# Performance work log

Measured on AMD Instinct MI355X. Metric: run time of the kernel, lower is better.

## Reference

```python
"""Hybrid autoregressive decoder trunk with parallel head groups in every layer (Hymba-style).

Each layer: RMSNorm -> one combined input projection whose columns are split among four
causal token-mixer head groups (Conformer conv module, DeepSeek-V3 multi-head latent
attention, multi-scale causal pooling, chunked gMLP spatial gating). Each group's output is
RMSNorm'd, the groups are concatenated and sent through one output projection, then added
to the residual. A pre-normed dense squared-ReLU MLP follows. One final RMSNorm.

Inputs:  x (BATCH, SEQ, D_MODEL) float32, positions (BATCH, SEQ) int32, per-layer weights
         stacked on a leading DEPTH axis.
Output:  (BATCH, SEQ, D_MODEL).
"""
import jax, jax.numpy as jnp
from jax import lax

D_MODEL = 1024
BATCH = 8
SEQ = 4096
DEPTH = 4

N_GROUPS = 4
GROUP_WIDTH = D_MODEL // N_GROUPS
D_MIX = N_GROUPS * GROUP_WIDTH
CONV_KERNEL = 31
MLA_HEADS = 4
MLA_NOPE = 64
MLA_ROPE = 32
MLA_V = GROUP_WIDTH // MLA_HEADS
MLA_Q_RANK = 192
MLA_KV_RANK = 128
ROPE_BASE = 10000.0
ATTN_BLOCK = 128
POOL_WINDOWS = (2, 4, 8, 16)
POOL_CH = GROUP_WIDTH // len(POOL_WINDOWS)
GMLP_HEADS = 4
GMLP_HEAD_DIM = GROUP_WIDTH // GMLP_HEADS
GMLP_CHUNK = 128
D_FF = 4 * D_MODEL
NORM_EPS = 1e-6

D_CONV_IN = 2 * GROUP_WIDTH
D_MLA_IN = MLA_Q_RANK + MLA_KV_RANK + MLA_ROPE
D_POOL_IN = GROUP_WIDTH
D_GMLP_IN = 2 * GROUP_WIDTH
D_IN = D_CONV_IN + D_MLA_IN + D_POOL_IN + D_GMLP_IN


def rms_norm(x, g):
    xf = x.astype(jnp.float32)
    y = xf * lax.rsqrt(jnp.mean(xf * xf, axis=-1, keepdims=True) + NORM_EPS)
    return (y * g.astype(jnp.float32)).astype(x.dtype)


def layer_norm(x, g, b):
    xf = x.astype(jnp.float32)
    mu = jnp.mean(xf, axis=-1, keepdims=True)
    var = jnp.mean(jnp.square(xf - mu), axis=-1, keepdims=True)
    y = (xf - mu) * lax.rsqrt(var + NORM_EPS)
    return (y * g.astype(jnp.float32) + b.astype(jnp.float32)).astype(x.dtype)


def rope_tables(positions):
    inv_freq = ROPE_BASE ** (-jnp.arange(0, MLA_ROPE, 2, dtype=jnp.float32) / MLA_ROPE)
    ang = positions.astype(jnp.float32)[..., None] * inv_freq
    return jnp.cos(ang), jnp.sin(ang)


def apply_rope(x, cos, sin):
    xf = x.astype(jnp.float32)
    x1, x2 = jnp.split(xf, 2, axis=-1)
    return jnp.concatenate([x1 * cos - x2 * sin, x2 * cos + x1 * sin], axis=-1).astype(x.dtype)


def conv_module(z, dw_w, dw_b, ln_g, ln_b, pw_w):
    a, g = jnp.split(z, 2, axis=-1)
    y = a * jax.nn.sigmoid(g)
    y = lax.conv_general_dilated(
        y, dw_w[:, None, :], window_strides=(1,), padding=[(CONV_KERNEL - 1, 0)],
        dimension_numbers=('NWC', 'WIO', 'NWC'), feature_group_count=GROUP_WIDTH) + dw_b
    y = jax.nn.silu(layer_norm(y, ln_g, ln_b))
    return y @ pw_w


def causal_block_attention(q, k, v):
    b, s, h, dk = q.shape
    n_blk = s // ATTN_BLOCK
    scale = dk ** -0.5
    q_blocks = q.reshape(b, n_blk, ATTN_BLOCK, h, dk).transpose(1, 0, 2, 3, 4)
    key_pos = jnp.arange(s)

    def attend(args):
        q_blk, blk = args
        scores = jnp.einsum('bqhd,bkhd->bhqk', q_blk, k).astype(jnp.float32) * scale
        query_pos = blk * ATTN_BLOCK + jnp.arange(ATTN_BLOCK)
        mask = key_pos[None, :] <= query_pos[:, None]
        probs = jax.nn.softmax(jnp.where(mask, scores, -jnp.inf), axis=-1).astype(v.dtype)
        return jnp.einsum('bhqk,bkhd->bqhd', probs, v)

    out = lax.map(attend, (q_blocks, jnp.arange(n_blk)))
    return out.transpose(1, 0, 2, 3, 4).reshape(b, s, h, v.shape[-1])


def latent_attention(z, cos, sin, q_norm_g, w_uq, kv_norm_g, w_ukv):
    b, s, _ = z.shape
    c_q, c_kv, k_rope = jnp.split(z, (MLA_Q_RANK, MLA_Q_RANK + MLA_KV_RANK), axis=-1)
    q = (rms_norm(c_q, q_norm_g) @ w_uq).reshape(b, s, MLA_HEADS, MLA_NOPE + MLA_ROPE)
    kv = (rms_norm(c_kv, kv_norm_g) @ w_ukv).reshape(b, s, MLA_HEADS, MLA_NOPE + MLA_V)
    q_nope, q_rope = jnp.split(q, (MLA_NOPE,), axis=-1)
    k_nope, v = jnp.split(kv, (MLA_NOPE,), axis=-1)
    q_rope = apply_rope(q_rope, cos[:, :, None, :], sin[:, :, None, :])
    k_rope = apply_rope(k_rope, cos, sin)[:, :, None, :]
    q = jnp.concatenate([q_nope, q_rope], axis=-1)
    k = jnp.concatenate([k_nope, jnp.broadcast_to(k_rope, (b, s, MLA_HEADS, MLA_ROPE))], axis=-1)
    return causal_block_attention(q, k, v).reshape(b, s, MLA_HEADS * MLA_V)


def multiscale_pool(z, pool_w, pool_scale):
    b, s, c = z.shape
    zf = z.astype(jnp.float32)
    csum = jnp.concatenate([jnp.zeros((b, 1, c), jnp.float32), jnp.cumsum(zf, axis=1)], axis=1)
    t = jnp.arange(s)
    outs = []
    for g, w in enumerate(POOL_WINDOWS):
        sl = slice(g * POOL_CH, (g + 1) * POOL_CH)
        lo = jnp.maximum(t + 1 - w, 0)
        win_sum = csum[:, 1:, sl] - csum[:, lo, sl]
        count = jnp.minimum(t + 1, w).astype(jnp.float32)
        y = win_sum / count[None, :, None] - zf[..., sl]
        outs.append(jnp.einsum('bsc,cd->bsd', y, pool_w[g].astype(jnp.float32)))
    return (jnp.concatenate(outs, axis=-1) * pool_scale.astype(jnp.float32)).astype(z.dtype)


def spatial_gating(z, norm_g, ws, bs):
    b, s, _ = z.shape
    u, v = jnp.split(z, 2, axis=-1)
    v = rms_norm(v, norm_g).reshape(b, s // GMLP_CHUNK, GMLP_CHUNK, GMLP_HEADS, GMLP_HEAD_DIM)
    causal = jnp.tril(jnp.ones((GMLP_CHUNK, GMLP_CHUNK), dtype=ws.dtype))
    gate = jnp.einsum('hij,bnjhd->bnihd', ws * causal, v) + bs.T[None, None, :, :, None]
    return u * gate.reshape(b, s, GROUP_WIDTH)


def setup_inputs(seed: int = 0) -> dict:
    key = jax.random.key(seed)
    ks = jax.random.split(key, 24)

    def normal(k, shape, scale):
        return jax.random.normal(k, shape, jnp.float32) * scale

    def gain(k, shape):
        return 1.0 + normal(k, shape, 0.05)

    positions = (jnp.arange(SEQ, dtype=jnp.int32)[None, :]
                 + jax.random.randint(ks[1], (BATCH, 1), 0, 1024, dtype=jnp.int32))
    return {
        'x': normal(ks[0], (BATCH, SEQ, D_MODEL), 1.0),
        'positions': positions,
        'mix_norm_g': gain(ks[2], (DEPTH, D_MODEL)),
        'w_in': normal(ks[3], (DEPTH, D_MODEL, D_IN), D_MODEL ** -0.5),
        'conv_dw_w': normal(ks[4], (DEPTH, CONV_KERNEL, GROUP_WIDTH), CONV_KERNEL ** -0.5),
        'conv_dw_b': normal(ks[5], (DEPTH, GROUP_WIDTH), 0.02),
        'conv_ln_g': gain(ks[6], (DEPTH, GROUP_WIDTH)),
        'conv_ln_b': normal(ks[7], (DEPTH, GROUP_WIDTH), 0.02),
        'conv_pw_w': normal(ks[8], (DEPTH, GROUP_WIDTH, GROUP_WIDTH), GROUP_WIDTH ** -0.5),
        'mla_q_norm_g': gain(ks[9], (DEPTH, MLA_Q_RANK)),
        'mla_w_uq': normal(ks[10], (DEPTH, MLA_Q_RANK, MLA_HEADS * (MLA_NOPE + MLA_ROPE)), MLA_Q_RANK ** -0.5),
        'mla_kv_norm_g': gain(ks[11], (DEPTH, MLA_KV_RANK)),
        'mla_w_ukv': normal(ks[12], (DEPTH, MLA_KV_RANK, MLA_HEADS * (MLA_NOPE + MLA_V)), MLA_KV_RANK ** -0.5),
        'pool_w': normal(ks[13], (DEPTH, len(POOL_WINDOWS), POOL_CH, POOL_CH), POOL_CH ** -0.5),
        'pool_scale': gain(ks[14], (DEPTH, GROUP_WIDTH)),
        'gmlp_norm_g': gain(ks[15], (DEPTH, GROUP_WIDTH)),
        'gmlp_ws': normal(ks[16], (DEPTH, GMLP_HEADS, GMLP_CHUNK, GMLP_CHUNK), GMLP_CHUNK ** -0.5),
        'gmlp_bs': 1.0 + normal(ks[17], (DEPTH, GMLP_HEADS, GMLP_CHUNK), 0.1),
        'group_norm_g': gain(ks[18], (DEPTH, N_GROUPS, GROUP_WIDTH)),
        'w_out': normal(ks[19], (DEPTH, D_MIX, D_MODEL), D_MIX ** -0.5),
        'ffn_norm_g': gain(ks[20], (DEPTH, D_MODEL)),
        'w_ff1': normal(ks[21], (DEPTH, D_MODEL, D_FF), D_MODEL ** -0.5),
        'w_ff2': normal(ks[22], (DEPTH, D_FF, D_MODEL), D_FF ** -0.5),
        'final_norm_g': gain(ks[23], (D_MODEL,)),
    }


def reference(x, positions, mix_norm_g, w_in, conv_dw_w, conv_dw_b, conv_ln_g, conv_ln_b, conv_pw_w,
              mla_q_norm_g, mla_w_uq, mla_kv_norm_g, mla_w_ukv, pool_w, pool_scale,
              gmlp_norm_g, gmlp_ws, gmlp_bs, group_norm_g, w_out, ffn_norm_g, w_ff1, w_ff2,
              final_norm_g):
    cos, sin = rope_tables(positions)
    split_at = (D_CONV_IN, D_CONV_IN + D_MLA_IN, D_CONV_IN + D_MLA_IN + D_POOL_IN)
    h = x
    for l in range(DEPTH):
        z = rms_norm(h, mix_norm_g[l]) @ w_in[l]
        z_conv, z_mla, z_pool, z_gmlp = jnp.split(z, split_at, axis=-1)
        o_conv = conv_module(z_conv, conv_dw_w[l], conv_dw_b[l], conv_ln_g[l], conv_ln_b[l], conv_pw_w[l])
        o_mla = latent_attention(z_mla, cos, sin, mla_q_norm_g[l], mla_w_uq[l], mla_kv_norm_g[l], mla_w_ukv[l])
        o_pool = multiscale_pool(z_pool, pool_w[l], pool_scale[l])
        o_gmlp = spatial_gating(z_gmlp, gmlp_norm_g[l], gmlp_ws[l], gmlp_bs[l])
        mixed = jnp.concatenate([rms_norm(o_conv, group_norm_g[l, 0]), rms_norm(o_mla, group_norm_g[l, 1]),
                                 rms_norm(o_pool, group_norm_g[l, 2]), rms_norm(o_gmlp, group_norm_g[l, 3])],
                                axis=-1)
        h = h + mixed @ w_out[l]
        f = jnp.square(jax.nn.relu(rms_norm(h, ffn_norm_g[l]) @ w_ff1[l]))
        h = h + f @ w_ff2[l]
    return rms_norm(h, final_norm_g)
```

## Files before the change

### kernel.hip

```cpp
#include <hip/hip_runtime.h>
#include <hip/hip_cooperative_groups.h>
#include <cstdio>
namespace cg = cooperative_groups;
#ifndef DUP_MASK
#define DUP_MASK 0
#endif
#ifndef MIX_MASK
#define MIX_MASK 15
#endif
#ifndef PH_MASK
#define PH_MASK 127
#endif

#define LAS __attribute__((address_space(3)))
typedef unsigned short bf16_t;
typedef short bf16x8 __attribute__((ext_vector_type(8)));
typedef short bf16x4 __attribute__((ext_vector_type(4)));
typedef float f32x4 __attribute__((ext_vector_type(4)));
typedef float f32x2 __attribute__((ext_vector_type(2)));
typedef float f32x16 __attribute__((ext_vector_type(16)));
typedef unsigned u32x4 __attribute__((ext_vector_type(4)));
typedef unsigned u32x2 __attribute__((ext_vector_type(2)));

constexpr int M_TOK = 32768, DM = 1024, SEQ = 4096, DEPTH = 4;
constexpr int DIN = 1632, DIN_P = 1792, DFF = 4096;
constexpr int ZC_G = 256, ZC_CQ = 512, ZC_CKV = 704, ZC_KR = 832, ZC_POOL = 864, ZC_U = 1120, ZC_V = 1376;
constexpr float EPS = 1e-6f;
constexpr float QSCALE = 0.14724444602590306f;

__constant__ float INV_FREQ[16] = {1.000000000e+00f, 5.623413324e-01f, 3.162277639e-01f, 1.778279394e-01f, 1.000000015e-01f, 5.623413250e-02f, 3.162277490e-02f, 1.778279431e-02f,
                                   9.999999776e-03f, 5.623413250e-03f, 3.162277630e-03f, 1.778279431e-03f, 1.000000047e-03f, 5.623413017e-04f, 3.162277571e-04f, 1.778279402e-04f};

constexpr size_t SZ_WIN = (size_t)DIN_P * DM * 2, SZ_WOUT = (size_t)DM * DM * 2, SZ_W1 = (size_t)DFF * DM * 2, SZ_W2 = SZ_W1;
constexpr size_t SZ_PW = 256 * 256 * 2, SZ_UQ = 384 * 192 * 2, SZ_UKV = 512 * 128 * 2, SZ_POOL = 4 * 64 * 64 * 2, SZ_GWS = 4 * 128 * 128 * 2;
constexpr size_t OFF_WIN = 0;
constexpr size_t OFF_WOUT = OFF_WIN + DEPTH * SZ_WIN;
constexpr size_t OFF_W1 = OFF_WOUT + DEPTH * SZ_WOUT;
constexpr size_t OFF_W2 = OFF_W1 + DEPTH * SZ_W1;
constexpr size_t OFF_PW = OFF_W2 + DEPTH * SZ_W2;
constexpr size_t OFF_UQ = OFF_PW + DEPTH * SZ_PW;
constexpr size_t OFF_UKV = OFF_UQ + DEPTH * SZ_UQ;
constexpr size_t OFF_POOL = OFF_UKV + DEPTH * SZ_UKV;
constexpr size_t OFF_GWS = OFF_POOL + DEPTH * SZ_POOL;
constexpr size_t OFF_HB = OFF_GWS + DEPTH * SZ_GWS;
constexpr size_t OFF_SSQA = OFF_HB + (size_t)M_TOK * DM * 2;
constexpr size_t OFF_SSQF = OFF_SSQA + (size_t)M_TOK * 16 * 4;
constexpr size_t OFF_SSQM = OFF_SSQF + (size_t)M_TOK * 16 * 4;
constexpr size_t OFF_ROPE = OFF_SSQM + (size_t)M_TOK * 4 * 4;
constexpr size_t OFF_UNION = OFF_ROPE + (size_t)M_TOK * 32 * 4;
constexpr size_t OFF_ZB = OFF_UNION;
constexpr size_t OFF_MIX = OFF_ZB + (size_t)M_TOK * DIN_P * 2;
constexpr size_t OFF_Q = OFF_MIX + (size_t)M_TOK * DM * 2;
constexpr size_t OFF_K = OFF_Q + (size_t)M_TOK * 384 * 2;
constexpr size_t OFF_VT = OFF_K + (size_t)M_TOK * 384 * 2;
constexpr size_t OFF_FB = OFF_UNION;
constexpr size_t WS_END = OFF_UNION + (size_t)M_TOK * DFF * 2;
constexpr size_t OFF_BAR = WS_END;
constexpr size_t WS_TOTAL = WS_END + 512;
static_assert(OFF_VT + (size_t)M_TOK * 256 * 2 <= WS_END, "union overflow");
static_assert(OFF_HB % 256 == 0 && OFF_UNION % 256 == 0, "align");

constexpr int LDS_BYTES = 163840;

struct Params;
typedef const __attribute__((address_space(4))) Params* KP;
struct Params {
    const float* x; const int* positions; const float* mix_norm_g; const float* w_in; const float* conv_dw_w; const float* conv_dw_b; const float* conv_ln_g; const float* conv_ln_b;
    const float* conv_pw_w; const float* mla_q_norm_g; const float* mla_w_uq; const float* mla_kv_norm_g; const float* mla_w_ukv; const float* pool_w; const float* pool_scale;
    const float* gmlp_norm_g; const float* gmlp_ws; const float* gmlp_bs; const float* group_norm_g; const float* w_out; const float* ffn_norm_g; const float* w_ff1; const float* w_ff2;
    const float* final_norm_g;
    float* out; unsigned char* ws;
    int ph_lo, ph_hi;
};

__device__ __forceinline__ unsigned pk2(float lo, float hi) { unsigned r; asm("v_cvt_pk_bf16_f32 %0, %1, %2" : "=v"(r) : "v"(lo), "v"(hi)); return r; }
__device__ __forceinline__ float bf_lo(unsigned w) { return __uint_as_float(w << 16); }
__device__ __forceinline__ float bf_hi(unsigned w) { return __uint_as_float(w & 0xffff0000u); }
__device__ __forceinline__ float wave_sum(float v) {
#pragma unroll
    for (int o = 1; o < 64; o <<= 1) v += __shfl_xor(v, o);
    return v;
}
__device__ __forceinline__ f32x4 mfma16(bf16x8 a, bf16x8 b, f32x4 c) { return __builtin_amdgcn_mfma_f32_16x16x32_bf16(a, b, c, 0, 0, 0); }
__device__ __forceinline__ f32x16 mfma32(bf16x8 a, bf16x8 b, f32x16 c) { return __builtin_amdgcn_mfma_f32_32x32x16_bf16(a, b, c, 0, 0, 0); }
__device__ __forceinline__ float fast_rcp(float x) { return __builtin_amdgcn_rcpf(x); }
__device__ __forceinline__ float fast_exp2(float x) { return __builtin_amdgcn_exp2f(x); }
__device__ __forceinline__ float sigmoidf_(float x) { return fast_rcp(1.0f + fast_exp2(-1.4426950408889634f * x)); }
__device__ __forceinline__ float sumsq8(u32x4 v) {
    float s = 0.f;
#pragma unroll
    for (int i = 0; i < 4; ++i) { const float a = bf_lo(v[i]), b = bf_hi(v[i]); s += a * a + b * b; }
    return s;
}
__device__ __forceinline__ bf16x8 as_bf16x8(u32x4 v) { return __builtin_bit_cast(bf16x8, v); }

template <int N> __device__ __forceinline__ void pin(u32x4 (&b)[N]) {
    static_assert(N == 2 || N == 4 || N == 5 || N == 6 || N == 8 || N == 16, "pin size");
    if constexpr (N == 2) asm volatile("" : "+v"(b[0]), "+v"(b[1]));
    else if constexpr (N == 4) asm volatile("" : "+v"(b[0]), "+v"(b[1]), "+v"(b[2]), "+v"(b[3]));
    else if constexpr (N == 5) asm volatile("" : "+v"(b[0]), "+v"(b[1]), "+v"(b[2]), "+v"(b[3]), "+v"(b[4]));
    else if constexpr (N == 6) asm volatile("" : "+v"(b[0]), "+v"(b[1]), "+v"(b[2]), "+v"(b[3]), "+v"(b[4]), "+v"(b[5]));
    else if constexpr (N == 8) asm volatile("" : "+v"(b[0]), "+v"(b[1]), "+v"(b[2]), "+v"(b[3]), "+v"(b[4]), "+v"(b[5]), "+v"(b[6]), "+v"(b[7]));
    else asm volatile("" : "+v"(b[0]), "+v"(b[1]), "+v"(b[2]), "+v"(b[3]), "+v"(b[4]), "+v"(b[5]), "+v"(b[6]), "+v"(b[7]), "+v"(b[8]), "+v"(b[9]), "+v"(b[10]), "+v"(b[11]), "+v"(b[12]), "+v"(b[13]), "+v"(b[14]), "+v"(b[15]));
}
template <int N> __device__ __forceinline__ void ldfr(u32x4 (&b)[N], const bf16_t* ptr) {
#pragma unroll
    for (int ks = 0; ks < N; ++ks) b[ks] = *(const u32x4*)(ptr + 32 * ks);
}
__device__ __forceinline__ float rsq(float x) { return __builtin_amdgcn_rsqf(x); }


namespace pg8 {
constexpr int BM = 256, BK = 64, HALF = 128, HTB = HALF * BK * 2, STAGE_BYTES = 8 * HTB, NXCD = 8, WGM = 8;
__host__ __device__ __forceinline__ int lds_byte(int r, int c) { const int st = (r >> 4) * 2 + (c >> 5), rr = r & 15, cc = c & 31, ob = rr * 64 + cc * 2; return st * 1024 + (ob ^ (((ob >> 9) & 1) << 5)); }
__host__ __device__ __forceinline__ void stage_rc(int b, int& R, int& C) { const int st = b / 1024, sb = b % 1024, swz = sb ^ (((sb >> 9) & 1) << 5); R = (st >> 1) * 16 + swz / 64; C = (st & 1) * 32 + (swz % 64) / 2; }
__host__ __device__ __forceinline__ int perm32(int rho) { const int n = rho >> 4, i = rho & 15; return 8 * (i >> 2) + 4 * n + (i & 3); }
struct Unit { int pm, pn; };
struct Gemm { const bf16_t* A; const bf16_t* Bt; int M, N, K; };
struct StaticOrder {
    int nM, nN, nwg, G, c;
    __host__ __device__ void init(int M, int N, int G_, int c_) { nM = M / BM; nN = N / BM; nwg = nM * nN; G = G_; c = c_; }
    __host__ __device__ bool next(int i, Unit& u) const {
        const long L = (long)i * G + c; if (L >= nwg) return false;
        int wgid = (int)L; { const int q = nwg / NXCD, r = nwg % NXCD, xcd = wgid % NXCD, off = wgid / NXCD; wgid = (xcd < r ? xcd * (q + 1) : r * (q + 1) + (xcd - r) * q) + off; }
        const int nig = WGM * nN, gid = wgid / nig, fm = gid * WGM, gsz = (nM - fm) < WGM ? (nM - fm) : WGM;
        u.pm = fm + ((wgid % nig) % gsz); u.pn = (wgid % nig) / gsz; return true;
    }
};

__device__ __forceinline__ float row_rs(const float* ssq, int row) {
    const f32x4* p = (const f32x4*)(ssq + (size_t)row * 16);
    const f32x4 a = p[0], b = p[1], c = p[2], d = p[3];
    const float s = ((a[0] + a[1]) + (a[2] + a[3])) + ((b[0] + b[1]) + (b[2] + b[3])) + ((c[0] + c[1]) + (c[2] + c[3])) + ((d[0] + d[1]) + (d[2] + d[3]));
    return 1.0f / sqrtf(s * (1.0f / DM) + EPS);
}
template <int ACT  > struct EpiScaleBf16 {
    static constexpr bool PERM = true;
    bf16_t* O; int ldc; const LAS float* rstab;
    __device__ __forceinline__ void operator()(const f32x4 (&acc)[2][2][4][2], const Unit& u, int ui, int wr, int wc, int fr, int fq) const {
        const int lrow0 = wr * 64 + fr, row0 = u.pm * BM + lrow0, col0 = u.pn * BM + wc * 32 + 8 * fq;
        float rsv[2][4];
#pragma unroll
        for (int ai = 0; ai < 2; ++ai)
#pragma unroll
            for (int m = 0; m < 4; ++m) rsv[ai][m] = rstab[ui * 256 + lrow0 + ai * HALF + m * 16];
#pragma unroll
        for (int ai = 0; ai < 2; ++ai)
#pragma unroll
            for (int m = 0; m < 4; ++m) {
                const int row = row0 + ai * HALF + m * 16; const float rs = rsv[ai][m];
                bf16_t* rowp = O + (size_t)row * ldc + col0;
#pragma unroll
                for (int bj = 0; bj < 2; ++bj) {
                    f32x4 v0 = acc[ai][bj][m][0] * rs, v1 = acc[ai][bj][m][1] * rs;
                    if (ACT == 1) {
#pragma unroll
                        for (int j = 0; j < 4; ++j) { const float a = fmaxf(v0[j], 0.f), b = fmaxf(v1[j], 0.f); v0[j] = a * a; v1[j] = b * b; }
                    }
                    u32x4 w; w.x = pk2(v0[0], v0[1]); w.y = pk2(v0[2], v0[3]); w.z = pk2(v1[0], v1[1]); w.w = pk2(v1[2], v1[3]);
                    *(u32x4*)(rowp + bj * HALF) = w;
                }
            }
    }
};
__device__ __forceinline__ void build_rs_table(LAS float* rstab, const StaticOrder& S, const float* ssq) {
    int tid = threadIdx.x; asm volatile("" : "+v"(tid));
    Unit u;
#pragma unroll 1
    for (int i0 = 0; i0 < 16; i0 += 8) {
        f32x4 pv[4][4]; bool ok[4];
#pragma unroll
        for (int q = 0; q < 4; ++q) { const int i = i0 + 2 * q + (tid >> 8); ok[q] = S.next(i, u);
            const f32x4* pp = (const f32x4*)(ssq + (size_t)((ok[q] ? u.pm : 0) * BM + (tid & 255)) * 16);
#pragma unroll
            for (int j = 0; j < 4; ++j) pv[q][j] = pp[j]; }
#pragma unroll
        for (int q = 0; q < 4; ++q) { const int i = i0 + 2 * q + (tid >> 8);
            const f32x4 a = pv[q][0], b = pv[q][1], c = pv[q][2], d = pv[q][3];
            const float sm = ((a[0] + a[1]) + (a[2] + a[3])) + ((b[0] + b[1]) + (b[2] + b[3])) + ((c[0] + c[1]) + (c[2] + c[3])) + ((d[0] + d[1]) + (d[2] + d[3]));
            if (ok[q]) rstab[i * 256 + (tid & 255)] = 1.0f / sqrtf(sm * (1.0f / DM) + EPS); }
    }
    __syncthreads();
}
struct EpiResidual {
    static constexpr bool PERM = true;
    bf16_t* hb; float* ssq;
    __device__ __forceinline__ void operator()(const f32x4 (&acc)[2][2][4][2], const Unit& u, int  , int wr, int wc, int fr, int fq) const {
        const int row0 = u.pm * BM + wr * 64 + fr, col0 = u.pn * BM + wc * 32 + 8 * fq;
        u32x4 rv[2][2];
#pragma unroll
        for (int bj = 0; bj < 2; ++bj) rv[0][bj] = *(const u32x4*)(hb + (size_t)row0 * DM + col0 + bj * HALF);
#pragma unroll
        for (int g = 0; g < 8; ++g) {
            const int ai = g >> 2, m = g & 3;
            const int row = row0 + ai * HALF + m * 16; const size_t off = (size_t)row * DM + col0; float s = 0.f;
            if (g < 7) { const int g1 = g + 1; const size_t off1 = (size_t)(row0 + (g1 >> 2) * HALF + (g1 & 3) * 16) * DM + col0;
#pragma unroll
                for (int bj = 0; bj < 2; ++bj) rv[g1 & 1][bj] = *(const u32x4*)(hb + off1 + bj * HALF); }
#pragma unroll
            for (int bj = 0; bj < 2; ++bj) {
                const u32x4 r = rv[g & 1][bj]; const f32x4 a0 = acc[ai][bj][m][0], a1 = acc[ai][bj][m][1];
                u32x4 o; o.x = pk2(bf_lo(r.x) + a0[0], bf_hi(r.x) + a0[1]); o.y = pk2(bf_lo(r.y) + a0[2], bf_hi(r.y) + a0[3]);
                o.z = pk2(bf_lo(r.z) + a1[0], bf_hi(r.z) + a1[1]); o.w = pk2(bf_lo(r.w) + a1[2], bf_hi(r.w) + a1[3]);
                *(u32x4*)(hb + off + bj * HALF) = o;
#pragma unroll
                for (int e = 0; e < 4; ++e) { const float x0 = bf_lo(o[e]), x1 = bf_hi(o[e]); s += x0 * x0 + x1 * x1; }
            }
            s += __shfl_xor(s, 16); s += __shfl_xor(s, 32);
            if (fq == 0) ssq[(size_t)row * 16 + u.pn * 4 + wc] = s;
        }
    }
// ... 434 lines not shown
            const f32x4 g0 = *(const f32x4*)(gg + 8 * i), g1 = *(const f32x4*)(gg + 8 * i + 4);
#pragma unroll
            for (int e = 0; e < 4; ++e) { const int d = 8 * i + 2 * e; const float ga = e < 2 ? g0[2 * e] : g1[2 * e - 4], gb = e < 2 ? g0[2 * e + 1] : g1[2 * e - 3];
                const unsigned pk = pk2(bf_lo(vv[i][e]) * rs * ga, bf_hi(vv[i][e]) * rs * gb);
                VT[(64 * q4 + d) * VLD + j] = (bf16_t)(pk & 0xffff); VT[(64 * q4 + d + 1) * VLD + j] = (bf16_t)(pk >> 16); }
        }
    }
    __syncthreads();
    norm_store<2>(accp, part1, mrow + 512 + 64 * (w >> 1) + 32 * (w & 1), fr);
    {
        const int h = w >> 1, t0 = 2 * (w & 1);
        bf16x8 vf[2][4];
#pragma unroll
        for (int n = 0; n < 2; ++n)
#pragma unroll
            for (int ks = 0; ks < 4; ++ks) vf[n][ks] = *(const LAS bf16x8*)(VT + (64 * h + 16 * (t0 + n) + fr) * VLD + 32 * ks + 8 * fq);
        const bf16_t* gwp = (const bf16_t*)(ws + OFF_GWS + l * SZ_GWS) + (size_t)(h * 128 + fr) * 128 + 8 * fq;
        u32x2 uu[16]; float bias[8];
#pragma unroll
        for (int mt = 0; mt < 8; ++mt) {
            bias[mt] = p->gmlp_bs[(l * 4 + h) * 128 + 16 * mt + fr];
#pragma unroll
            for (int n = 0; n < 2; ++n) uu[2 * mt + n] = *(const u32x2*)(zb + (size_t)(c0 + 16 * mt + fr) * DIN_P + ZC_U + 64 * h + 16 * (t0 + n) + 4 * fq);
        }
        f32x4 acc[8][2];
#pragma unroll
        for (int mp = 0; mp < 4; ++mp) {
            u32x4 wf[8];
#pragma unroll
            for (int q = 0; q < 2; ++q)
#pragma unroll
                for (int ks = 0; ks < 4; ++ks) wf[4 * q + ks] = *(const u32x4*)(gwp + (size_t)(16 * (2 * mp + q)) * 128 + 32 * (ks <= mp ? ks : 0));
            pin(wf);
#pragma unroll
            for (int q = 0; q < 2; ++q)
#pragma unroll
                for (int n = 0; n < 2; ++n) { f32x4 a = (f32x4){0.f, 0.f, 0.f, 0.f};
#pragma unroll
                    for (int ks = 0; ks < 4; ++ks) if (ks <= mp) a = mfma16(vf[n][ks], as_bf16x8(wf[4 * q + ks]), a);
                    const int mt = 2 * mp + q; const u32x2 u2 = uu[2 * mt + n]; const float bs_ = bias[mt];
                    a[0] = bf_lo(u2.x) * (a[0] + bs_); a[1] = bf_hi(u2.x) * (a[1] + bs_); a[2] = bf_lo(u2.y) * (a[2] + bs_); a[3] = bf_hi(u2.y) * (a[3] + bs_);
                    acc[mt][n] = a; }
        }
        part_sumsq<2>(acc, part0, w, fr, fq);
        __syncthreads();
        norm_store<2>(acc, part0, mrow + 768 + 64 * h + 16 * t0, fr);
    }
    __syncthreads();
}

constexpr int KLD = 104, VSLD = 136, KS_BYTES = 128 * KLD * 2, VS_BYTES = 64 * VSLD * 2, KV_BUF = KS_BYTES + VS_BYTES;

__device__ __forceinline__ void attn_block(KP p, LAS unsigned char* lds, int bh, int q0) {
    int tid = threadIdx.x; asm volatile("" : "+v"(tid));
    const int lane = tid & 63, w = __builtin_amdgcn_readfirstlane(tid >> 6), lr = lane & 31, lh = lane >> 5;
    unsigned char* ws = p->ws;
    const bf16_t* Qg = (const bf16_t*)(ws + OFF_Q) + (size_t)bh * SEQ * 96;
    const bf16_t* Kg = (const bf16_t*)(ws + OFF_K) + (size_t)bh * SEQ * 96;
    const bf16_t* Vg = (const bf16_t*)(ws + OFF_VT) + (size_t)bh * 64 * SEQ;
    const int qrow = q0 + 32 * w + lr, wave_q0 = q0 + 32 * w;
    bf16x8 qf[6];
#pragma unroll
    for (int ks = 0; ks < 6; ++ks) qf[ks] = *(const bf16x8*)(Qg + (size_t)qrow * 96 + 16 * ks + 8 * lh);
    f32x16 o0, o1;
#pragma unroll
    for (int i = 0; i < 16; ++i) { o0[i] = 0.f; o1[i] = 0.f; }
    float mrun = -1e30f, lrun = 0.f;
    const int nst = (q0 + 256) / 128;
    u32x4 rk[3], rv[2];
#pragma unroll
    for (int i = 0; i < 3; ++i) { const int q = tid + 512 * i; rk[i] = *(const u32x4*)(Kg + (size_t)(q / 12) * 96 + 8 * (q % 12)); }
#pragma unroll
    for (int i = 0; i < 2; ++i) { const int q = tid + 512 * i; rv[i] = *(const u32x4*)(Vg + (size_t)(q >> 4) * SEQ + 8 * (q & 15)); }
    for (int st = 0; st < nst; ++st) {
        LAS bf16_t* ksm0 = (LAS bf16_t*)(lds + (st & 1) * KV_BUF); LAS bf16_t* vsm0 = (LAS bf16_t*)(lds + (st & 1) * KV_BUF + KS_BYTES);
#pragma unroll
        for (int i = 0; i < 3; ++i) { const int q = tid + 512 * i; *(LAS u32x4*)(ksm0 + (q / 12) * KLD + 8 * (q % 12)) = rk[i]; }
#pragma unroll
        for (int i = 0; i < 2; ++i) { const int q = tid + 512 * i; *(LAS u32x4*)(vsm0 + (q >> 4) * VSLD + 8 * (q & 15)) = rv[i]; }
        if (st + 1 < nst) {
            const int k1 = 128 * (st + 1);
#pragma unroll
            for (int i = 0; i < 3; ++i) { const int q = tid + 512 * i; rk[i] = *(const u32x4*)(Kg + (size_t)(k1 + q / 12) * 96 + 8 * (q % 12)); }
#pragma unroll
            for (int i = 0; i < 2; ++i) { const int q = tid + 512 * i; rv[i] = *(const u32x4*)(Vg + (size_t)(q >> 4) * SEQ + k1 + 8 * (q & 15)); }
        }
        __syncthreads();
#pragma unroll
        for (int sub = 0; sub < 2; ++sub) {
        const int kt = 2 * st + sub;
        const LAS bf16_t* ksm = ksm0 + 64 * sub * KLD; const LAS bf16_t* vsm = vsm0 + 64 * sub;
        if (64 * kt <= wave_q0 + 31) {
            f32x16 s0, s1;
#pragma unroll
            for (int i = 0; i < 16; ++i) { s0[i] = 0.f; s1[i] = 0.f; }
            u32x4 ka[6], kb[6];
#pragma unroll
            for (int ks = 0; ks < 6; ++ks) { ka[ks] = *(const LAS u32x4*)(ksm + lr * KLD + 16 * ks + 8 * lh); kb[ks] = *(const LAS u32x4*)(ksm + (32 + lr) * KLD + 16 * ks + 8 * lh); }
            pin(ka); pin(kb);
#pragma unroll
            for (int ks = 0; ks < 6; ++ks) { s0 = mfma32(as_bf16x8(ka[ks]), qf[ks], s0); s1 = mfma32(as_bf16x8(kb[ks]), qf[ks], s1); }
            u32x4 va[4], vb[4];
#pragma unroll
            for (int q = 0; q < 4; ++q) { const LAS bf16_t* vp = vsm + lr * VSLD + 16 * q + 8 * lh; va[q] = *(const LAS u32x4*)vp; vb[q] = *(const LAS u32x4*)(vp + 32 * VSLD); }
            if (64 * kt + 63 > wave_q0) {
#pragma unroll
                for (int i = 0; i < 16; ++i) { const int key = 64 * kt + (i & 3) + 8 * (i >> 2) + 4 * lh;
                    if (key > qrow) s0[i] = -1e30f; if (key + 32 > qrow) s1[i] = -1e30f; }
            }
            float mx = s0[0];
#pragma unroll
            for (int i = 1; i < 16; ++i) mx = fmaxf(mx, s0[i]);
#pragma unroll
            for (int i = 0; i < 16; ++i) mx = fmaxf(mx, s1[i]);
            mx = fmaxf(mx, __shfl_xor(mx, 32));
            if (__builtin_amdgcn_ballot_w64(mx > mrun) != 0ull) {
                const float mnew = fmaxf(mrun, mx), alpha = fast_exp2(mrun - mnew);
                lrun *= alpha; mrun = mnew; o0 = o0 * alpha; o1 = o1 * alpha;
            }
            float rsum = 0.f;
#pragma unroll
            for (int i = 0; i < 16; ++i) { s0[i] = fast_exp2(s0[i] - mrun); s1[i] = fast_exp2(s1[i] - mrun); rsum += s0[i] + s1[i]; }
            lrun += rsum;
            pin(va); pin(vb);
#pragma unroll
            for (int q = 0; q < 4; ++q) {
                u32x4 pw;
#pragma unroll
                for (int e = 0; e < 4; ++e) pw[e] = (q >> 1) == 0 ? pk2(s0[8 * (q & 1) + 2 * e], s0[8 * (q & 1) + 2 * e + 1]) : pk2(s1[8 * (q & 1) + 2 * e], s1[8 * (q & 1) + 2 * e + 1]);
                const bf16x8 pf = as_bf16x8(pw);
                o0 = mfma32(as_bf16x8(va[q]), pf, o0); o1 = mfma32(as_bf16x8(vb[q]), pf, o1);
            }
        }
        }
    }
    const float ltot = lrun + __shfl_xor(lrun, 32), inv = fast_rcp(ltot);
    o0 = o0 * inv; o1 = o1 * inv;
    float ss = 0.f;
#pragma unroll
    for (int i = 0; i < 16; ++i) ss += o0[i] * o0[i] + o1[i] * o1[i];
    ss += __shfl_xor(ss, 32);
    const int b = bh >> 2, hd = bh & 3; const size_t grow = (size_t)b * SEQ + qrow;
    if (lh == 0) ((float*)(ws + OFF_SSQM))[grow * 4 + hd] = ss;
    bf16_t* od = (bf16_t*)(ws + OFF_MIX) + grow * DM + 256 + 64 * hd + 4 * lh;
#pragma unroll
    for (int g = 0; g < 4; ++g) {
        u32x2 a, c; a.x = pk2(o0[4 * g], o0[4 * g + 1]); a.y = pk2(o0[4 * g + 2], o0[4 * g + 3]); c.x = pk2(o1[4 * g], o1[4 * g + 1]); c.y = pk2(o1[4 * g + 2], o1[4 * g + 3]);
        *(u32x2*)(od + 8 * g) = a; *(u32x2*)(od + 32 + 8 * g) = c;
    }
    __syncthreads();
}


__device__ __forceinline__ void grid_barrier(unsigned* ctr, unsigned k, unsigned nwg) {
    asm volatile("s_waitcnt vmcnt(0) lgkmcnt(0)" ::: "memory");
    __syncthreads();
    if (threadIdx.x == 0) {
        unsigned* gen = ctr + 64;
        __builtin_amdgcn_fence(__ATOMIC_RELEASE, "agent");
        asm volatile("s_waitcnt vmcnt(0)" ::: "memory");
        const unsigned old = __hip_atomic_fetch_add(ctr, 1u, __ATOMIC_RELAXED, __HIP_MEMORY_SCOPE_AGENT);
        if (old + 1u == k * nwg) __hip_atomic_store(gen, k, __ATOMIC_RELAXED, __HIP_MEMORY_SCOPE_AGENT);
        else { unsigned spins = 0; while (__hip_atomic_load(gen, __ATOMIC_RELAXED, __HIP_MEMORY_SCOPE_AGENT) < k) { __builtin_amdgcn_s_sleep(2); if (++spins > (1u << 24)) break; } }
        __builtin_amdgcn_fence(__ATOMIC_ACQUIRE, "agent");
        asm volatile("s_waitcnt vmcnt(0)" ::: "memory");
    }
    __syncthreads();
}

__global__ void __launch_bounds__(512) fwd_kernel(Params p_arg) {
    extern __shared__ __attribute__((aligned(16))) unsigned char smem[];
    LAS unsigned char* lds = (LAS unsigned char*)smem;
    cg::grid_group grid = cg::this_grid();
    const int ph_lo = p_arg.ph_lo, ph_hi = p_arg.ph_hi;
    unsigned nbar = 0;
    if (ph_lo < 0) grid.sync();
    for (int ph = ph_lo; ph < ph_hi; ++ph)
    for (int rep = 0; rep < 1 + ((DUP_MASK >> (ph == 0 ? 0 : (ph == 1 + 7 * DEPTH ? 31 : 1 + (ph - 1) % 7))) & 1); ++rep) {
        if (ph > ph_lo || rep > 0) {
            ++nbar;
            grid_barrier((unsigned*)(p_arg.ws + OFF_BAR), nbar, gridDim.x);
        }
        KP p = (KP)__builtin_amdgcn_kernarg_segment_ptr();
        asm volatile("" : "+s"(p));
        unsigned char* ws = p->ws;
        int tid = threadIdx.x; asm volatile("" : "+v"(tid));
        const int lane = tid & 63, wave = tid >> 6;
        const int gw = blockIdx.x * 8 + wave, NGW = gridDim.x * 8;
        if (ph == 0) {
#if PH_MASK & 1
 phase_prologue(p, lds);
#endif
 continue; }
        if (ph == 1 + 7 * DEPTH) {
            const float* ssq = (const float*)(ws + OFF_SSQA);
            for (int r4 = gw; r4 < M_TOK / 4; r4 += NGW) {
                u32x4 xv[8];
#pragma unroll
                for (int q = 0; q < 4; ++q)
#pragma unroll
                    for (int j = 0; j < 2; ++j) xv[2 * q + j] = *((const u32x4*)((const bf16_t*)(ws + OFF_HB) + (size_t)(4 * r4 + q) * DM) + lane + 64 * j);
                float sp = ssq[(size_t)(4 * r4) * 16 + lane];
                pin(xv);
                sp += __shfl_xor(sp, 1); sp += __shfl_xor(sp, 2); sp += __shfl_xor(sp, 4); sp += __shfl_xor(sp, 8);
                const float rsl = rsq(sp * (1.0f / DM) + EPS);
#pragma unroll
                for (int q = 0; q < 4; ++q) {
                    const float rs = __shfl(rsl, 16 * q);
#pragma unroll
                    for (int j = 0; j < 2; ++j) {
                        const f32x4* gg = (const f32x4*)(p->final_norm_g + 512 * j + 8 * lane); const f32x4 g0 = gg[0], g1 = gg[1]; const u32x4 v = xv[2 * q + j];
                        f32x4* orow = (f32x4*)(p->out + (size_t)(4 * r4 + q) * DM + 512 * j + 8 * lane);
                        orow[0] = (f32x4){bf_lo(v.x) * rs * g0[0], bf_hi(v.x) * rs * g0[1], bf_lo(v.y) * rs * g0[2], bf_hi(v.y) * rs * g0[3]};
                        orow[1] = (f32x4){bf_lo(v.z) * rs * g1[0], bf_hi(v.z) * rs * g1[1], bf_lo(v.w) * rs * g1[2], bf_hi(v.w) * rs * g1[3]};
                    }
                }
            }
            continue;
        }
        const int l = (ph - 1) / 7, sub = (ph - 1) % 7;
        pg8::StaticOrder S;
#if PH_MASK & 2
        if (sub == 0) {
            pg8::Gemm g{(const bf16_t*)(ws + OFF_HB), (const bf16_t*)(ws + OFF_WIN + l * SZ_WIN), M_TOK, DIN_P, DM};
            S.init(M_TOK, DIN_P, gridDim.x, blockIdx.x);
            LAS float* rstab = (LAS float*)(lds + pg8::STAGE_BYTES);
            pg8::build_rs_table(rstab, S, (const float*)(ws + OFF_SSQA));
            pg8::EpiScaleBf16<0> E{(bf16_t*)(ws + OFF_ZB), DIN_P, rstab};
            pg8::gemm_phase(lds, g, S, E);
        } else
#endif
#if PH_MASK & 4
        if (sub == 1) {
            for (int ch = blockIdx.x; ch < M_TOK / 128; ch += gridDim.x) mixer_chunk(p, lds, l, ch);
        } else
#endif
#if PH_MASK & 8
        if (sub == 2) {
            for (int it0 = blockIdx.x; it0 < 256; it0 += gridDim.x) { const int it = (it0 & 7) * 32 + (it0 >> 3);
                const int bh = it >> 3, pr = it & 7; attn_block(p, lds, bh, 256 * pr); attn_block(p, lds, bh, 256 * (15 - pr)); }
        } else
#endif
        if (sub == 3) {
            const float* sm = (const float*)(ws + OFF_SSQM); bf16_t* mixed = (bf16_t*)(ws + OFF_MIX);
            for (int r8 = gw; r8 < M_TOK / 8; r8 += NGW) {
                u32x4 mv[4]; f32x4 s4[4];
#pragma unroll
                for (int q = 0; q < 4; ++q) { const int row = 8 * r8 + 2 * q + (lane >> 5); s4[q] = *(const f32x4*)(sm + (size_t)row * 4); mv[q] = *(const u32x4*)(mixed + (size_t)row * DM + 256 + 8 * (lane & 31)); }
                pin(mv);
#pragma unroll
                for (int q = 0; q < 4; ++q) { const int row = 8 * r8 + 2 * q + (lane >> 5);
                    const float rs = rsq(((s4[q][0] + s4[q][1]) + (s4[q][2] + s4[q][3])) * (1.0f / 256.0f) + EPS); u32x4 v = mv[q];
#pragma unroll
                    for (int e = 0; e < 4; ++e) v[e] = pk2(bf_lo(v[e]) * rs, bf_hi(v[e]) * rs);
                    *(u32x4*)(mixed + (size_t)row * DM + 256 + 8 * (lane & 31)) = v; }
            }
        } else
#if PH_MASK & 16
        if (sub == 4) {
            pg8::Gemm g{(const bf16_t*)(ws + OFF_MIX), (const bf16_t*)(ws + OFF_WOUT + l * SZ_WOUT), M_TOK, DM, DM};
            S.init(M_TOK, DM, gridDim.x, blockIdx.x);
            pg8::EpiResidual E{(bf16_t*)(ws + OFF_HB), (float*)(ws + OFF_SSQF)};
            pg8::gemm_phase(lds, g, S, E);
        } else
#endif
#if PH_MASK & 32
        if (sub == 5) {
            pg8::Gemm g{(const bf16_t*)(ws + OFF_HB), (const bf16_t*)(ws + OFF_W1 + l * SZ_W1), M_TOK, DFF, DM};
            S.init(M_TOK, DFF, gridDim.x, blockIdx.x);
            LAS float* rstab = (LAS float*)(lds + pg8::STAGE_BYTES);
            pg8::build_rs_table(rstab, S, (const float*)(ws + OFF_SSQF));
            pg8::EpiScaleBf16<1> E{(bf16_t*)(ws + OFF_FB), DFF, rstab};
            pg8::gemm_phase(lds, g, S, E);
        } else
#endif
#if PH_MASK & 64
        if (sub == 6) {
            pg8::Gemm g{(const bf16_t*)(ws + OFF_FB), (const bf16_t*)(ws + OFF_W2 + l * SZ_W2), M_TOK, DM, DFF};
            S.init(M_TOK, DM, gridDim.x, blockIdx.x);
            pg8::EpiResidual E{(bf16_t*)(ws + OFF_HB), (float*)(ws + OFF_SSQA)};
            pg8::gemm_phase(lds, g, S, E);
        }
#endif
        {}
    }
}

#ifndef N_LAUNCH_MODE
#define N_LAUNCH_MODE 0
#endif

extern "C" void kernel_launch(void* const* d_in, const int* in_sizes, int n_in, void* d_out, int out_size, void* d_ws, size_t ws_size, hipStream_t stream) {
    static int grid = 0;
    if (grid == 0) {
        if (n_in != 24 || ws_size < WS_TOTAL) { fprintf(stderr, "kernel_launch: unexpected n_in %d / ws_size %zu (need %zu)\n", n_in, ws_size, (size_t)WS_TOTAL); grid = -1; return; }
        int dev = 0, cus = 0, per_cu = 0;
        hipGetDevice(&dev); hipDeviceGetAttribute(&cus, hipDeviceAttributeMultiprocessorCount, dev);
        if (hipFuncSetAttribute((const void*)fwd_kernel, hipFuncAttributeMaxDynamicSharedMemorySize, LDS_BYTES) != hipSuccess) { fprintf(stderr, "kernel_launch: hipFuncSetAttribute failed\n"); grid = -1; return; }
        if (hipOccupancyMaxActiveBlocksPerMultiprocessor(&per_cu, (const void*)fwd_kernel, 512, LDS_BYTES) != hipSuccess || per_cu < 1) { fprintf(stderr, "kernel_launch: occupancy query says %d\n", per_cu); per_cu = 1; }
        (void)hipGetLastError();
        grid = cus * 1;
    }
    if (grid < 0) return;
    Params p{};
    p.x = (const float*)d_in[0]; p.positions = (const int*)d_in[1]; p.mix_norm_g = (const float*)d_in[2]; p.w_in = (const float*)d_in[3]; p.conv_dw_w = (const float*)d_in[4];
    p.conv_dw_b = (const float*)d_in[5]; p.conv_ln_g = (const float*)d_in[6]; p.conv_ln_b = (const float*)d_in[7]; p.conv_pw_w = (const float*)d_in[8]; p.mla_q_norm_g = (const float*)d_in[9];
    p.mla_w_uq = (const float*)d_in[10]; p.mla_kv_norm_g = (const float*)d_in[11]; p.mla_w_ukv = (const float*)d_in[12]; p.pool_w = (const float*)d_in[13]; p.pool_scale = (const float*)d_in[14];
    p.gmlp_norm_g = (const float*)d_in[15]; p.gmlp_ws = (const float*)d_in[16]; p.gmlp_bs = (const float*)d_in[17]; p.group_norm_g = (const float*)d_in[18]; p.w_out = (const float*)d_in[19];
    p.ffn_norm_g = (const float*)d_in[20]; p.w_ff1 = (const float*)d_in[21]; p.w_ff2 = (const float*)d_in[22]; p.final_norm_g = (const float*)d_in[23];
    p.out = (float*)d_out; p.ws = (unsigned char*)d_ws;
    constexpr int NPH = 2 + 7 * DEPTH;
#if N_LAUNCH_MODE == 0
    p.ph_lo = 0; p.ph_hi = NPH;
    (void)hipMemsetAsync((unsigned char*)d_ws + OFF_BAR, 0, 512, stream);
    void* args[] = {&p};
    hipError_t e = hipLaunchCooperativeKernel((const void*)fwd_kernel, dim3(grid), dim3(512), args, LDS_BYTES, stream);
    if (e != hipSuccess) fprintf(stderr, "cooperative launch failed: %s (grid %d)\n", hipGetErrorString(e), grid);
#else
    for (int ph = 0; ph < NPH; ++ph) { p.ph_lo = ph; p.ph_hi = ph + 1; hipLaunchKernelGGL(fwd_kernel, dim3(grid), dim3(512), LDS_BYTES, stream, p); }
#endif
}
```

Before: 4.198 ms.

## Replace flat grid barrier with hierarchical per-XCD barrier

Swaps the single global atomic-counter grid barrier for a two-level barrier. Workgroups first arrive on a counter for their own XCD (the XCC id is read from a hardware register), and only the last arrival per XCD joins a top-level counter. Per-XCD workgroup counts are discovered at launch, and a timeout flag lets spinners bail out. The aim is to cut cross-die atomic contention and barrier latency across about 30 phase barriers, at the cost of more atomics on the critical path and a larger barrier workspace.

```diff
diff --git a/kernel.hip b/kernel.hip
--- a/kernel.hip
+++ b/kernel.hip
@@ -56,7 +56,7 @@
 constexpr size_t OFF_FB = OFF_UNION;
 constexpr size_t WS_END = OFF_UNION + (size_t)M_TOK * DFF * 2;
 constexpr size_t OFF_BAR = WS_END;
-constexpr size_t WS_TOTAL = WS_END + 512;
+constexpr size_t WS_TOTAL = WS_END + 16384;
 static_assert(OFF_VT + (size_t)M_TOK * 256 * 2 <= WS_END, "union overflow");
 static_assert(OFF_HB % 256 == 0 && OFF_UNION % 256 == 0, "align");
 
@@ -797,20 +797,57 @@
 }
 
 
-__device__ __forceinline__ void grid_barrier(unsigned* ctr, unsigned k, unsigned nwg) {
+#define XB_TMO      128
+#define XB_XCNT(j)  (256  + 64 * (j))
+#define XB_XSUB(j)  (1280 + 64 * (j))
+#define XB_XGEN(j)  (2304 + 64 * (j))
+#define XB_TOP      3328
+#define XB_TOPGEN   3392
+#define XB_SPIN_CAP (1u << 20)
+__device__ __forceinline__ unsigned xb_ld(unsigned* p)              { return __hip_atomic_load(p, __ATOMIC_RELAXED, __HIP_MEMORY_SCOPE_AGENT); }
+__device__ __forceinline__ unsigned xb_add(unsigned* p, unsigned v) { return __hip_atomic_fetch_add(p, v, __ATOMIC_RELAXED, __HIP_MEMORY_SCOPE_AGENT); }
+__device__ __forceinline__ unsigned xb_xcc_id() { return (unsigned)__builtin_amdgcn_s_getreg((3 << 11) | 20) & 0xFu; }
+#define XB_SPIN(cond, bar) do { unsigned _sp = 0; while (cond) { __builtin_amdgcn_s_sleep(1); \
+    if ((++_sp & 255u) == 0u) { if (xb_ld(&(bar)[XB_TMO])) break; if (_sp > XB_SPIN_CAP) { atomicAdd(&(bar)[XB_TMO], 1u); break; } } } } while (0)
+__device__ __forceinline__ void xb_complete(unsigned* bar, unsigned x, unsigned& nloc, unsigned& nx) {
+    const unsigned G = gridDim.x;
+    unsigned sum, cnt, mine, sp = 0u;
+    for (;;) {
+        sum = 0u; cnt = 0u; mine = 0u;
+#pragma unroll
+        for (unsigned j = 0; j < 16; ++j) { const unsigned c = xb_ld(&bar[XB_XCNT(j)]); sum += c; cnt += (c > 0u) ? 1u : 0u; mine = (j == x) ? c : mine; }
+        if (sum == G) break;
+        __builtin_amdgcn_s_sleep(1);
+        if ((++sp & 255u) == 0u) { if (xb_ld(&bar[XB_TMO])) break; if (sp > XB_SPIN_CAP) { atomicAdd(&bar[XB_TMO], 1u); break; } }
+    }
+    nloc = mine > 0u ? mine : 1u; nx = cnt > 0u ? cnt : 1u;
+}
+__device__ __forceinline__ void grid_barrier(unsigned* bar, const unsigned x, unsigned& nloc, unsigned& nx) {
     asm volatile("s_waitcnt vmcnt(0) lgkmcnt(0)" ::: "memory");
     __syncthreads();
     if (threadIdx.x == 0) {
-        unsigned* gen = ctr + 64;
-        __builtin_amdgcn_fence(__ATOMIC_RELEASE, "agent");
-        asm volatile("s_waitcnt vmcnt(0)" ::: "memory");
-        const unsigned old = __hip_atomic_fetch_add(ctr, 1u, __ATOMIC_RELAXED, __HIP_MEMORY_SCOPE_AGENT);
-        if (old + 1u == k * nwg) __hip_atomic_store(gen, k, __ATOMIC_RELAXED, __HIP_MEMORY_SCOPE_AGENT);
-        else { unsigned spins = 0; while (__hip_atomic_load(gen, __ATOMIC_RELAXED, __HIP_MEMORY_SCOPE_AGENT) < k) { __builtin_amdgcn_s_sleep(2); if (++spins > (1u << 24)) break; } }
-        __builtin_amdgcn_fence(__ATOMIC_ACQUIRE, "agent");
-        asm volatile("s_waitcnt vmcnt(0)" ::: "memory");
-    }
-    __syncthreads();
+        __builtin_amdgcn_s_waitcnt(0);
+        if (nloc == 0u) xb_complete(bar, x, nloc, nx);
+        const unsigned old = xb_add(&bar[XB_XSUB(x)], 1u);
+        const unsigned gen = old / nloc;
+        if (old + 1u == (gen + 1u) * nloc) {
+            __builtin_amdgcn_fence(__ATOMIC_RELEASE, "agent");
+            asm volatile("s_waitcnt vmcnt(0)" ::: "memory");
+            const unsigned og = xb_add(&bar[XB_TOP], 1u);
+            const unsigned tg = og / nx;
+            if (og + 1u == (tg + 1u) * nx) xb_add(&bar[XB_TOPGEN], 1u);
+            else XB_SPIN(xb_ld(&bar[XB_TOPGEN]) == tg, bar);
+            __builtin_amdgcn_fence(__ATOMIC_ACQUIRE, "agent");
+            xb_add(&bar[XB_XGEN(x)], 1u);
+            asm volatile("s_waitcnt vmcnt(0)" ::: "memory");
+        } else {
+            XB_SPIN(xb_ld(&bar[XB_XGEN(x)]) == gen, bar);
+            __builtin_amdgcn_fence(__ATOMIC_ACQUIRE, "agent");
+            asm volatile("s_waitcnt vmcnt(0)" ::: "memory");
+        }
+    }
+    __syncthreads();
+    nloc = __builtin_amdgcn_readfirstlane(nloc); nx = __builtin_amdgcn_readfirstlane(nx);
 }
 
 __global__ void __launch_bounds__(512) fwd_kernel(Params p_arg) {
@@ -819,12 +856,14 @@
     cg::grid_group grid = cg::this_grid();
     const int ph_lo = p_arg.ph_lo, ph_hi = p_arg.ph_hi;
     unsigned nbar = 0;
+    unsigned* const xbar = (unsigned*)(p_arg.ws + OFF_BAR); const unsigned xcc = xb_xcc_id(); unsigned xb_nloc = 0u, xb_nx = 0u;
+    if (threadIdx.x == 0) (void)xb_add(&xbar[XB_XCNT(xcc)], 1u);
     if (ph_lo < 0) grid.sync();
     for (int ph = ph_lo; ph < ph_hi; ++ph)
     for (int rep = 0; rep < 1 + ((DUP_MASK >> (ph == 0 ? 0 : (ph == 1 + 7 * DEPTH ? 31 : 1 + (ph - 1) % 7))) & 1); ++rep) {
         if (ph > ph_lo || rep > 0) {
             ++nbar;
-            grid_barrier((unsigned*)(p_arg.ws + OFF_BAR), nbar, gridDim.x);
+            grid_barrier(xbar, xcc, xb_nloc, xb_nx);
         }
         KP p = (KP)__builtin_amdgcn_kernarg_segment_ptr();
         asm volatile("" : "+s"(p));
@@ -957,7 +996,7 @@
     constexpr int NPH = 2 + 7 * DEPTH;
 #if N_LAUNCH_MODE == 0
     p.ph_lo = 0; p.ph_hi = NPH;
-    (void)hipMemsetAsync((unsigned char*)d_ws + OFF_BAR, 0, 512, stream);
+    (void)hipMemsetAsync((unsigned char*)d_ws + OFF_BAR, 0, 16384, stream);
     void* args[] = {&p};
     hipError_t e = hipLaunchCooperativeKernel((const void*)fwd_kernel, dim3(grid), dim3(512), args, LDS_BYTES, stream);
     if (e != hipSuccess) fprintf(stderr, "cooperative launch failed: %s (grid %d)\n", hipGetErrorString(e), grid);
```

Result: faster. 4.066 ms (-3.1%).
